# Kernel tuning notes

Measured on AMD Instinct MI355X. Metric: run time of the kernel, lower is better.

The kernel has to match this reference:

```python
import jax, jax.numpy as jnp
from jax import lax
import numpy as np

D_MODEL = 1024
BATCH = 4
SEQ = 4096
DEPTH = 4
DEC_BATCH = 8
DEC_SEQ = 8192

N_EVEN = (DEPTH + 1) // 2
N_ODD = DEPTH // 2
NORM_EPS = 1e-6
CHUNK = 64
Q_BLOCK = 128

GLA_HEADS = 4
GLA_DK = D_MODEL // 8
GLA_DV = D_MODEL // 4
GLA_LR = 16
GLA_GATE_NORM = 16.0
GLA_K_TOT = GLA_HEADS * GLA_DK
GLA_V_TOT = GLA_HEADS * GLA_DV

POOL_GROUPS = 4
POOL_WINDOWS = (2, 4, 8, 16)
POOL_DG = D_MODEL // 8
POOL_W = POOL_GROUPS * POOL_DG

MLA_HEADS = 8
MLA_NOPE = D_MODEL // 16
MLA_ROPE = D_MODEL // 32
MLA_DV = D_MODEL // 16
MLA_Q_LORA = 3 * D_MODEL // 8
MLA_KV_LORA = D_MODEL // 4
MLA_W = MLA_HEADS * MLA_DV
ROPE_THETA = 10000.0

ML_HEADS = 4
ML_DH = D_MODEL // 8
ML_W = ML_HEADS * ML_DH

E_SPLITS = (GLA_K_TOT, GLA_K_TOT, GLA_V_TOT, GLA_V_TOT, 2 * GLA_LR, POOL_W, POOL_W)
E_COLS = sum(E_SPLITS)
E_OUT = GLA_V_TOT + POOL_W
O_SPLITS = (MLA_Q_LORA, MLA_KV_LORA, MLA_ROPE, MLA_W, ML_W, ML_W, ML_W, ML_W, 4 * ML_HEADS, ML_W)
O_COLS = sum(O_SPLITS)
O_OUT = MLA_W + ML_W


F32 = jnp.float32


def rmsnorm(x, g):
    xf = x.astype(F32)
    y = xf * lax.rsqrt(jnp.mean(xf * xf, axis=-1, keepdims=True) + NORM_EPS) * g.astype(F32)
    return y.astype(x.dtype)


def head_rmsnorm(o, g):
    y = o * lax.rsqrt(jnp.mean(o * o, axis=-1, keepdims=True) + NORM_EPS) * g.astype(F32)
    B, H, S, d = y.shape
    return y.transpose(0, 2, 1, 3).reshape(B, S, H * d)


def split_cols(z, sizes):
    idx = [int(i) for i in np.cumsum(sizes)[:-1]]
    return jnp.split(z, idx, axis=-1)


def to_heads(t, n_heads):
    B, S, _ = t.shape
    return t.reshape(B, S, n_heads, -1).transpose(0, 2, 1, 3)


def flip_seq(t):
    return jnp.flip(t, axis=2)


def chunk_first(t):
    B, H, S = t.shape[:3]
    t = t.reshape(B, H, S // CHUNK, CHUNK, *t.shape[3:])
    return jnp.moveaxis(t, 2, 0)


def chunk_last(t):
    t = jnp.moveaxis(t, 0, 2)
    B, H, N, L = t.shape[:4]
    return t.reshape(B, H, N * L, *t.shape[4:])


def gla_scan(q, k, v, log_a, inclusive):
    B, H, S, dk = q.shape
    dv = v.shape[-1]
    mask = jnp.tril(jnp.ones((CHUNK, CHUNK), bool), 0 if inclusive else -1)

    def step(state, inp):
        qc, kc, vc, ac = inp
        b = jnp.cumsum(ac, axis=-2)
        b_last = b[..., -1:, :]
        qe = qc * jnp.exp(b)
        a = jnp.einsum('bhid,bhjd->bhij', qe, kc * jnp.exp(-b))
        a = jnp.where(mask, a, 0.0)
        o = jnp.einsum('bhij,bhjv->bhiv', a, vc) + jnp.einsum('bhid,bhdv->bhiv', qe, state)
        state = (jnp.exp(b_last)[..., 0, :, None] * state
                 + jnp.einsum('bhjd,bhjv->bhdv', kc * jnp.exp(b_last - b), vc))
        return state, o

    init = jnp.zeros((B, H, dk, dv), F32)
    _, o = lax.scan(step, init, (chunk_first(q), chunk_first(k), chunk_first(v), chunk_first(log_a)))
    return chunk_last(o)


def mlstm_scan(q, k, v, log_i, log_f, inclusive):
    B, H, S, dk = q.shape
    dv = v.shape[-1]
    mask = jnp.tril(jnp.ones((CHUNK, CHUNK), bool), 0 if inclusive else -1)

    def step(carry, inp):
        C, n, m = carry
        qc, kc, vc, li, lf = inp
        b = jnp.cumsum(lf, axis=-1)
        g = b[..., -1]
        d = jnp.where(mask, b[..., :, None] - b[..., None, :] + li[..., None, :], -jnp.inf)
        inter = b + m[..., None]
        m_t = jnp.maximum(inter, jnp.max(d, axis=-1))
        s = jnp.einsum('bhid,bhjd->bhij', qc, kc) * jnp.exp(d - m_t[..., None])
        e = jnp.exp(inter - m_t)
        num = jnp.einsum('bhij,bhjv->bhiv', s, vc) + e[..., None] * jnp.einsum('bhid,bhdv->bhiv', qc, C)
        den = jnp.sum(s, axis=-1) + e * jnp.einsum('bhid,bhd->bhi', qc, n)
        h = num / jnp.maximum(jnp.abs(den), jnp.exp(-m_t))[..., None]
        lw = g[..., None] - b + li
        m_new = jnp.maximum(g + m, jnp.max(lw, axis=-1))
        wk = jnp.exp(lw - m_new[..., None])
        decay = jnp.exp(g + m - m_new)
        C = decay[..., None, None] * C + jnp.einsum('bhj,bhjd,bhjv->bhdv', wk, kc, vc)
        n = decay[..., None] * n + jnp.einsum('bhj,bhjd->bhd', wk, kc)
        return (C, n, m_new), h

    init = (jnp.zeros((B, H, dk, dv), F32), jnp.zeros((B, H, dk), F32), jnp.zeros((B, H), F32))
    _, h = lax.scan(step, init, (chunk_first(q), chunk_first(k), chunk_first(v),
                                 chunk_first(log_i), chunk_first(log_f)))
    return chunk_last(h)


def multiscale_pool(u, pool_w, pool_scale):
    B, S, _ = u.shape
    ug = u.astype(F32).reshape(B, S, POOL_GROUPS, POOL_DG)
    cs = jnp.concatenate([jnp.zeros_like(ug[:, :1]), jnp.cumsum(ug, axis=1)], axis=1)
    pos = jnp.arange(S)
    outs = []
    for gi, w in enumerate(POOL_WINDOWS):
        lo = jnp.clip(pos - w // 2, 0, S)
        hi = jnp.clip(pos + w // 2, 0, S)
        csg = cs[:, :, gi]
        win_sum = jnp.take(csg, hi, axis=1) - jnp.take(csg, lo, axis=1)
        cnt = (hi - lo).astype(F32)[None, :, None]
        outs.append(win_sum / cnt - ug[:, :, gi])
    pooled = jnp.stack(outs, axis=2)
    mixed = jnp.einsum('bsgc,gcd->bsgd', pooled, pool_w.astype(F32)).reshape(B, S, POOL_W)
    return mixed * pool_scale.astype(F32)


def rope_tables(S):
    inv = ROPE_THETA ** (-jnp.arange(0, MLA_ROPE, 2, dtype=F32) / MLA_ROPE)
    ang = jnp.arange(S, dtype=F32)[:, None] * inv[None, :]
    return jnp.cos(ang), jnp.sin(ang)


def apply_rope(x, cos, sin):
    xf = x.astype(F32)
    x1, x2 = jnp.split(xf, 2, axis=-1)
    return jnp.concatenate([x1 * cos - x2 * sin, x2 * cos + x1 * sin], axis=-1).astype(x.dtype)


def mla_attention(q_nope, q_rope, k_nope, k_rope, v):
    B, S, H, _ = q_nope.shape
    scale = (MLA_NOPE + MLA_ROPE) ** -0.5
    nb = S // Q_BLOCK

    def blocks(t):
        return jnp.moveaxis(t.reshape(B, nb, Q_BLOCK, *t.shape[2:]), 1, 0)

    def attend(qs):
        qn, qr = qs
        s = (jnp.einsum('bqhd,bkhd->bhqk', qn, k_nope, preferred_element_type=F32)
             + jnp.einsum('bqhr,bkr->bhqk', qr, k_rope, preferred_element_type=F32)) * scale
        p = jax.nn.softmax(s, axis=-1)
        return jnp.einsum('bhqk,bkhd->bqhd', p.astype(v.dtype), v)

    o = lax.map(attend, (blocks(q_nope), blocks(q_rope)))
    return jnp.moveaxis(o, 0, 1).reshape(B, S, H * MLA_DV)


def even_layer(h, w_in, a_up, a_bias, gla_norm_g, pool_w, pool_scale, w_out):
    B, S, _ = h.shape
    z = h @ w_in
    q, k, v, gla_gate, a_lr, pool_u, pool_gate = split_cols(z, E_SPLITS)
    q = to_heads(q, GLA_HEADS).astype(F32) * GLA_DK ** -0.5
    k = to_heads(k, GLA_HEADS).astype(F32)
    v = to_heads(v, GLA_HEADS).astype(F32)
    lr_f, lr_b = jnp.split(a_lr, 2, axis=-1)
    log_a_f = jax.nn.log_sigmoid((lr_f @ a_up[0] + a_bias[0]).astype(F32)) / GLA_GATE_NORM
    log_a_b = jax.nn.log_sigmoid((lr_b @ a_up[1] + a_bias[1]).astype(F32)) / GLA_GATE_NORM
    log_a_f = to_heads(log_a_f, GLA_HEADS)
    log_a_b = to_heads(log_a_b, GLA_HEADS)
    o = (gla_scan(q, k, v, log_a_f, True)
         + flip_seq(gla_scan(flip_seq(q), flip_seq(k), flip_seq(v), flip_seq(log_a_b), False)))
    gla_out = head_rmsnorm(o, gla_norm_g).astype(h.dtype) * jax.nn.silu(gla_gate)
    pool_out = multiscale_pool(pool_u, pool_w, pool_scale).astype(h.dtype) * jax.nn.silu(pool_gate)
    return jnp.concatenate([gla_out, pool_out], axis=-1) @ w_out


def odd_layer(h, cos, sin, w_in, q_norm_g, q_up, kv_norm_g, kv_up, if_bias, ml_norm_g, w_out):
    B, S, _ = h.shape
    z = h @ w_in
    cq, ckv, k_rope, mla_gate, mq, mk, mv, mo, mif, ml_gate = split_cols(z, O_SPLITS)
    qh = (rmsnorm(cq, q_norm_g) @ q_up).reshape(B, S, MLA_HEADS, MLA_NOPE + MLA_ROPE)
    q_nope, q_rope = qh[..., :MLA_NOPE], qh[..., MLA_NOPE:]
    kvh = (rmsnorm(ckv, kv_norm_g) @ kv_up).reshape(B, S, MLA_HEADS, MLA_NOPE + MLA_DV)
    k_nope, v_mla = kvh[..., :MLA_NOPE], kvh[..., MLA_NOPE:]
    q_rope = apply_rope(q_rope, cos[:, None, :], sin[:, None, :])
    k_rope = apply_rope(k_rope, cos, sin)
    mla_out = mla_attention(q_nope, q_rope, k_nope, k_rope, v_mla) * jax.nn.silu(mla_gate)
    q = to_heads(mq, ML_HEADS).astype(F32)
    k = to_heads(mk, ML_HEADS).astype(F32) * ML_DH ** -0.5
    v = to_heads(mv, ML_HEADS).astype(F32)
    gates = (mif.astype(F32) + if_bias.astype(F32)).reshape(B, S, 4, ML_HEADS).transpose(2, 0, 3, 1)
    li_f, li_b = gates[0], gates[1]
    lf_f, lf_b = jax.nn.log_sigmoid(gates[2]), jax.nn.log_sigmoid(gates[3])
    hm = (mlstm_scan(q, k, v, li_f, lf_f, True)
          + flip_seq(mlstm_scan(flip_seq(q), flip_seq(k), flip_seq(v), flip_seq(li_b), flip_seq(lf_b), False)))
    ml_out = head_rmsnorm(hm, ml_norm_g) * jax.nn.sigmoid(mo.astype(F32))
    ml_out = ml_out.astype(h.dtype) * jax.nn.silu(ml_gate)
    return jnp.concatenate([mla_out.astype(h.dtype), ml_out], axis=-1) @ w_out


def trunk(x, norm_g, final_norm_g, e_w_in, e_gla_a_up, e_gla_a_bias, e_gla_norm_g, e_pool_w,
          e_pool_scale, e_w_out, o_w_in, o_q_norm_g, o_q_up, o_kv_norm_g, o_kv_up, o_if_bias,
          o_mlstm_norm_g, o_w_out):
    S = x.shape[1]
    cos, sin = rope_tables(S)
    for layer in range(DEPTH):
        h = rmsnorm(x, norm_g[layer])
        i = layer // 2
        if layer % 2 == 0:
            y = even_layer(h, e_w_in[i], e_gla_a_up[i], e_gla_a_bias[i], e_gla_norm_g[i],
                           e_pool_w[i], e_pool_scale[i], e_w_out[i])
        else:
            y = odd_layer(h, cos, sin, o_w_in[i], o_q_norm_g[i], o_q_up[i], o_kv_norm_g[i], o_kv_up[i],
                          o_if_bias[i], o_mlstm_norm_g[i], o_w_out[i])
        x = x + y.astype(x.dtype)
    return rmsnorm(x, final_norm_g)


def setup_inputs(seed: int = 0) -> dict:
    key = jax.random.key(seed)
    ks = jax.random.split(key, 24)
# ... rest of the reference not shown
```

## Files before the change

### kernel.hip

```cpp
#include <hip/hip_runtime.h>
#include <hip/hip_cooperative_groups.h>
#include <cstdio>
namespace cg = cooperative_groups;

#ifndef SINGLE_LAUNCH
#define SINGLE_LAUNCH 1
#endif
#ifndef PHMASK
#define PHMASK 0xFFFF
#endif
#define PH_ON(b) ((PHMASK >> (b)) & 1)
#ifndef PROBE_GEMM
#define PROBE_GEMM 0
#endif
#ifndef PROBE_ATTN
#define PROBE_ATTN 0
#endif
#ifndef PROBE_CHAIN
#define PROBE_CHAIN 0
#endif
#ifndef PROBE_A
#define PROBE_A 0
#endif
#ifndef PROBE_B
// ... 153 lines not shown
    if (n < 1664) return 384 + (n - 1408);
    if (n < 2176) return 672 + (n - 1664);
    if (n < 2688) return 1184 + (n - 2176);
    if (n < 3200) return 2720 + (n - 2688);
    if (n < 3712) return 3248 + (n - 3200);
    if (n < 3744) return 640 + (n - 3712);
    return 3232 + (n - 3744);
  }
  if (mode == 2) {
    if (n < 512) return (n >> 6) * 96 + (n & 63);
    const int r = n - 512;
    return (r >> 5) * 96 + 64 + (r & 31);
  }
  if (mode == 3) {
    if (n < 512) return (n >> 6) * 128 + (n & 63);
    const int r = n - 512;
    return (r >> 6) * 128 + 64 + (r & 63);
  }
  return n;
}

__device__ void prep_weight(const float* __restrict__ W, int K, int N, int Npad, const float* __restrict__ gsc,
                            bf16_t* __restrict__ out, char* smem, int mode = 0, int Nsrc_ = 0) {
  const int Nsrc = Nsrc_ ? Nsrc_ : N;
  const int tid = otid();
  float* sT = (float*)smem;
  const int tn = Npad >> 6, tk = K >> 6;
  for (int tile = blockIdx.x; tile < tn * tk; tile += gridDim.x) {
    const int n0 = (tile / tk) << 6, k0 = (tile % tk) << 6;
    __syncthreads();
#pragma unroll 4
    for (int i = 0; i < 16; ++i) {
      const int idx = tid + 256 * i;
      const int kk = idx >> 6, nn = idx & 63;
      float v = 0.f;
      if (n0 + nn < N) {
        v = W[(size_t)(k0 + kk) * Nsrc + colmap(mode, n0 + nn)];
        if (gsc) v *= gsc[k0 + kk];
      }
      sT[nn * 65 + kk] = v;
    }
    __syncthreads();
#pragma unroll 4
    for (int i = 0; i < 16; ++i) {
      const int idx = tid + 256 * i;
      const int nn = idx >> 6, kk = idx & 63;
      out[(size_t)(n0 + nn) * K + k0 + kk] = f2bf(sT[nn * 65 + kk]);
    }
  }
}

__device__ void phase_prep(const Params& p, char* smem) {
  long gtid = (long)blockIdx.x * 256 + otid();
  long gsize = (long)gridDim.x * 256;
  for (int l = 0; l < 2; ++l) {
    prep_weight(p.e_w_in + (long)l * DM * NE, DM, NE, NE_PAD, p.norm_g + (2 * l) * DM, p.WinE + (long)l * NE_PAD * DM, smem);
    prep_weight(p.o_w_in + (long)l * DM * 3760, DM, NO, NO_PAD, p.norm_g + (2 * l + 1) * DM, p.WinO + (long)l * NO_PAD * DM, smem, 1, 3760);
    prep_weight(p.e_w_out + (long)l * 1536 * DM, 1536, DM, DM, nullptr, p.WoutE + (long)l * DM * 1536, smem);
    prep_weight(p.o_w_out + (long)l * 1024 * DM, 1024, DM, DM, nullptr, p.WoutO + (long)l * DM * 1024, smem);
    prep_weight(p.o_q_up + (long)l * 384 * 768, 384, 768, 768, p.o_q_norm_g + l * 384, p.QupT + (long)l * 768 * 384, smem, 2);
    prep_weight(p.o_kv_up + (long)l * 256 * 1024, 256, 1024, 1024, p.o_kv_norm_g + l * 256, p.KVupT + (long)l * 1024 * 256, smem, 3);
    for (int gi = 0; gi < 4; ++gi)
      prep_weight(p.e_pool_w + (long)(l * 4 + gi) * 128 * 128, 128, 128, 128, nullptr, p.PoolWT + (long)(l * 4 + gi) * 128 * 128, smem);
    for (long idx = gtid; idx < 2 * 512 * 32; idx += gsize) {
      int r = (int)(idx & 31);
      int d = (int)((idx >> 5) & 511);
      int dir = (int)(idx >> 14);
      float v = (r < 16) ? p.e_a_up[((long)(l * 2 + dir) * 16 + r) * 512 + d] : 0.f;
      p.AupT[((long)(l * 2 + dir) * 512 + d) * 32 + r] = f2bf(v);
    }
  }
  if (gtid < 32) p.counters[gtid] = 0;
  {
    const int tid_ = otid();
    const int lane = tid_ & 63, w = tid_ >> 6;
    for (int tok = blockIdx.x * 4 + w; tok < T_TOK; tok += gridDim.x * 4) {
      const float* xp = xrow(p.x_prompt, p.x_sample, tok) + 16 * lane;
      float ssv = 0.f;
      unsigned pk[8];
#pragma unroll
      for (int i = 0; i < 4; ++i) {
        const f32x4 v = *(const f32x4*)(xp + 4 * i);
        ssv += v[0] * v[0] + v[1] * v[1] + v[2] * v[2] + v[3] * v[3];
        pk[2 * i] = pk2bf(v[0], v[1]);
        pk[2 * i + 1] = pk2bf(v[2], v[3]);
      }
      uint4 o0, o1;
      o0.x = pk[0]; o0.y = pk[1]; o0.z = pk[2]; o0.w = pk[3];
      o1.x = pk[4]; o1.y = pk[5]; o1.z = pk[6]; o1.w = pk[7];
      *(uint4*)(p.TMP + (size_t)tok * DM + 16 * lane) = o0;
      *(uint4*)(p.TMP + (size_t)tok * DM + 16 * lane + 8) = o1;
      ssv = wave_sum(ssv);
      if (lane < 8) p.SSQ[(size_t)tok * 8 + lane] = (lane == 0) ? ssv : 0.f;
    }
  }
}

constexpr int G_LD = 40;
constexpr int G_BUF = (128 + 256) * G_LD;

template <int AMODE, int NI, class Epi>
__device__ __forceinline__ void gemm_phase(int Mtiles, int Ntiles, int K, const bf16_t* __restrict__ Bt, const float* ssq, const float* unused_,
                           const bf16_t* A1, int ld1, int K1, const bf16_t* A2, int ld2, const Epi& epi, char* smem) {
  bf16_t* sbase = (bf16_t*)smem;
  float* sR = (float*)(smem + 70144);
  const int tid = otid(), lane = tid & 63, w = tid >> 6, c = lane & 15, g = lane >> 4;
  const int wm = w >> 1, wn = w & 1;
  const int nk = K / 32;
  const int xcd = blockIdx.x & 7, lb0 = blockIdx.x >> 3, nlb = gridDim.x >> 3;
  const int mper = Mtiles >> 3;
  for (int lt = lb0; lt < mper * Ntiles; lt += nlb) {
    const int mt = xcd * mper + lt / Ntiles, nt = lt % Ntiles;
    constexpr int BN = 32 * NI;
    const int m0 = mt * 128, n0 = nt * BN;
    f32x4 acc[4][NI];
#pragma unroll
    for (int i = 0; i < 4; ++i)
#pragma unroll
      for (int j = 0; j < NI; ++j) acc[i][j] = zero4();
    float ss[2] = {0.f, 0.f};
    bf16x8 ra0[2], ra1[2];
    bf16x8 rb0[NI / 2], rb1[NI / 2];
    const unsigned boff = (unsigned)(tid >> 2) * K + 8 * (tid & 3);
    const bf16_t* bbase = Bt + (size_t)n0 * K;
#define G_LOAD(RA, RB, KT)                                                                          \
  {                                                                                                 \
    const int k0_ = (KT) * 32;                                                                      \
    const bf16_t* base_;                                                                            \
    int ld_;                                                                                        \
    if (k0_ < K1) { base_ = A1 + (size_t)m0 * ld1 + k0_; ld_ = ld1; }                               \
    else { base_ = A2 + (size_t)m0 * ld2 + (k0_ - K1); ld_ = ld2; }                                 \
    _Pragma("unroll") for (int i = 0; i < 2; ++i)                                                   \
      RA[i] = *(const bf16x8*)(base_ + (unsigned)((tid >> 2) + 64 * i) * ld_ + 8 * (tid & 3));      \
    _Pragma("unroll") for (int i = 0; i < NI / 2; ++i)                                              \
      RB[i] = *(const bf16x8*)(bbase + k0_ + boff + (unsigned)(64 * i) * K);                        \
  }
#define G_STORE(RA, RB, BUF)                                                                        \
  {                                                                                                 \
    bf16_t* sA_ = sbase + (BUF) * G_BUF;                                                            \
    bf16_t* sB_ = sA_ + 128 * G_LD;                                                                 \
    _Pragma("unroll") for (int i = 0; i < 2; ++i) {                                                 \
      bf16x8 v = RA[i];                                                                             \
      if constexpr (AMODE == 2) {                                                                   \
        _Pragma("unroll") for (int e = 0; e < 8; ++e) {                                             \
          float f = bf2f((bf16_t)v[e]);                                                             \
          ss[i] += f * f;                                                                           \
        }                                                                                           \
      }                                                                                             \
      *(bf16x8*)(sA_ + ((tid >> 2) + 64 * i) * G_LD + 8 * (tid & 3)) = v;                           \
    }                                                                                               \
    _Pragma("unroll") for (int i = 0; i < NI / 2; ++i)                                              \
      *(bf16x8*)(sB_ + ((tid >> 2) + 64 * i) * G_LD + 8 * (tid & 3)) = RB[i];                       \
  }
#define G_COMPUTE(BUF)                                                                              \
  {                                                                                                 \
    const bf16_t* sA_ = sbase + (BUF) * G_BUF;                                                      \
    const bf16_t* sB_ = sA_ + 128 * G_LD;                                                           \
    bf16x8 af[4];                                                                                   \
    _Pragma("unroll") for (int mi = 0; mi < 4; ++mi)                                                \
      af[mi] = *(const bf16x8*)(sA_ + (wm * 64 + mi * 16 + c) * G_LD + g * 8);                      \
    bf16x8 bq[2];                                                                                   \
    bq[0] = *(const bf16x8*)(sB_ + (wn * (16 * NI) + c) * G_LD + g * 8);                            \
    _Pragma("unroll") for (int ni = 0; ni < NI; ++ni) {                                             \
      if (ni + 1 < NI)                                                                              \
        bq[(ni + 1) & 1] = *(const bf16x8*)(sB_ + (wn * (16 * NI) + (ni + 1) * 16 + c) * G_LD + g * 8); \
      _Pragma("unroll") for (int mi = 0; mi < 4; ++mi) acc[mi][ni] = mfma16(af[mi], bq[ni & 1], acc[mi][ni]); \
    }                                                                                               \
  }
    __syncthreads();
    if constexpr (AMODE == 3) {
      if (tid < 128) {
        const f32x4 p0 = *(const f32x4*)(ssq + (size_t)(m0 + tid) * 8);
        const f32x4 p1 = *(const f32x4*)(ssq + (size_t)(m0 + tid) * 8 + 4);
        const float sv = (p0[0] + p0[1]) + (p0[2] + p0[3]) + (p1[0] + p1[1]) + (p1[2] + p1[3]);
        sR[tid] = rsqrtf(sv * (1.f / 1024.f) + EPS);
      }
    }
    G_LOAD(ra0, rb0, 0)
    G_LOAD(ra1, rb1, 1)
    G_STORE(ra0, rb0, 0)
    __syncthreads();
    for (int kt = 0; kt < nk; kt += 2) {
      G_LOAD(ra0, rb0, min(kt + 2, nk - 1))
      G_COMPUTE(0)
      G_STORE(ra1, rb1, 1)
      __syncthreads();
      G_LOAD(ra1, rb1, min(kt + 3, nk - 1))
      G_COMPUTE(1)
      if (kt + 2 < nk) G_STORE(ra0, rb0, 0)
      __syncthreads();
    }
    if constexpr (AMODE == 2) {
#pragma unroll
      for (int i = 0; i < 2; ++i) {
        float sv = ss[i];
        sv += sxor(sv, 1, lane); sv += sxor(sv, 2, lane);
        if ((tid & 3) == 0) sR[(tid >> 2) + 64 * i] = rsqrtf(sv / (float)K + EPS);
      }
      __syncthreads();
    }
    if constexpr (Epi::staged) {
      bf16_t* sT = sbase;
      const float esc = epi.scale();
      const bool both = epi.both(n0);
#pragma unroll 1
      for (int pass = 0; pass < (both ? 2 : 1); ++pass) {
      const bool tr = both ? (pass == 1) : epi.transposed(n0);
      if (pass) __syncthreads();
      if (tr) {
#pragma unroll
        for (int mi = 0; mi < 4; ++mi) {
          const int row = wm * 64 + mi * 16 + 4 * g;
          const float r0 = sR[row] * esc, r1 = sR[row + 1] * esc, r2 = sR[row + 2] * esc, r3 = sR[row + 3] * esc;
#pragma unroll
          for (int ni = 0; ni < NI; ++ni) {
            uint2 o;
            o.x = pk2bf(acc[mi][ni][0] * r0, acc[mi][ni][1] * r1);
            o.y = pk2bf(acc[mi][ni][2] * r2, acc[mi][ni][3] * r3);
            *(uint2*)(sT + (wn * (16 * NI) + ni * 16 + c) * 136 + row) = o;
          }
        }
      } else {
#pragma unroll
        for (int mi = 0; mi < 4; ++mi) {
          const int row = wm * 64 + mi * 16 + 4 * g;
          const float r0 = sR[row] * esc, r1 = sR[row + 1] * esc, r2 = sR[row + 2] * esc, r3 = sR[row + 3] * esc;
#pragma unroll
          for (int ni = 0; ni < NI; ++ni) {
            bf16_t* d = sT + row * (BN + 8) + wn * (16 * NI) + ni * 16 + c;
            d[0] = f2bf(acc[mi][ni][0] * r0);
            d[BN + 8] = f2bf(acc[mi][ni][1] * r1);
            d[2 * (BN + 8)] = f2bf(acc[mi][ni][2] * r2);
            d[3 * (BN + 8)] = f2bf(acc[mi][ni][3] * r3);
          }
        }
      }
      if (pass == 0) epi.template direct<NI>(m0, n0, wm, wn, g, c, acc, sR);
      __syncthreads();
      if (tr) {
#pragma unroll 4
        for (int i = 0; i < 2 * NI; ++i) {
          const int id = tid + 256 * i;
          const int col = id >> 4, rc = id & 15;
          bf16x8 v = *(const bf16x8*)(sT + col * 136 + 8 * rc);
          epi.store_t(m0 + 8 * rc, n0 + col, v);
        }
      } else {
#pragma unroll 4
        for (int i = 0; i < 2 * NI; ++i) {
          const int id = tid + 256 * i;
          const int row = id / (4 * NI), cc = id % (4 * NI);
          const bf16_t* sp = sT + row * (BN + 8) + 8 * cc;
          bf16x8 v = *(const bf16x8*)sp;
          epi.store_n(m0 + row, n0 + 8 * cc, v, sp);
        }
      }
      }
    } else {
      float* sF = (float*)smem;
#pragma unroll 1
      for (int half = 0; half < 2; ++half) {
        if (half) __syncthreads();
        if (wm == half) {
#pragma unroll
          for (int mi = 0; mi < 4; ++mi)
#pragma unroll
            for (int ni = 0; ni < NI; ++ni)
#pragma unroll
              for (int j = 0; j < 4; ++j) sF[(mi * 16 + 4 * g + j) * 260 + wn * (16 * NI) + ni * 16 + c] = acc[mi][ni][j];
        }
        __syncthreads();
#pragma unroll 4
        for (int i = 0; i < 16; ++i) {
          const int row = w * 16 + i;
          const int tok = m0 + half * 64 + row;
          const int col = n0 + 4 * lane;
          const f32x4 a = *(const f32x4*)(sF + row * 260 + 4 * lane);
          const f32x4 xo = *(const f32x4*)(xrow(epi.xa, epi.xb, tok) + col);
          f32x4 xn;
          xn[0] = xo[0] + a[0]; xn[1] = xo[1] + a[1]; xn[2] = xo[2] + a[2]; xn[3] = xo[3] + a[3];
          float sv = xn[0] * xn[0] + xn[1] * xn[1] + xn[2] * xn[2] + xn[3] * xn[3];
          sv = wave_sum(sv);
          if (!epi.dry) {
            *(f32x4*)(epi.out + (size_t)tok * DM + col) = xn;
            if (epi.hb) {
              uint2 o;
              o.x = pk2bf(xn[0], xn[1]);
              o.y = pk2bf(xn[2], xn[3]);
              *(uint2*)(epi.hb + (size_t)tok * DM + col) = o;
            }
            if (lane == 0) epi.ssq[(size_t)tok * 8 + (n0 >> 8)] = sv;
          }
        }
      }
    }
  }
#undef G_LOAD
#undef G_STORE
#undef G_COMPUTE
}

__device__ __forceinline__ void rope_cs(int pos, int i, float& co, float& si) {
  float inv = exp2f(-(float)i * (13.287712379549449f / 16.f));
  float ang = (float)pos * inv;
  float n = rintf(ang * 0.15915494309189535f);
  float r = fmaf(-n, 6.28125f, ang);
  r = fmaf(-n, 0.0019353071795864769f, r);
  float rf = r * 0.15915494309189535f;
  si = __builtin_amdgcn_sinf(rf);
  co = __builtin_amdgcn_cosf(rf);
}

__device__ __forceinline__ void rope_chunk(int pos, int i0, bf16x8 x1, bf16x8 x2, bf16x8& o1, bf16x8& o2) {
#pragma unroll
  for (int e = 0; e < 8; ++e) {
    float co, si;
    rope_cs(pos, i0 + e, co, si);
    float a = bf2f((bf16_t)x1[e]), b = bf2f((bf16_t)x2[e]);
    o1[e] = (short)f2bf(a * co - b * si);
    o2[e] = (short)f2bf(b * co + a * si);
  }
}

struct EpiEvenIn {
  static constexpr bool staged = true;
  bf16_t *Qb, *Kt, *VtE, *Gb, *LRb, *PUb, *PGb;
  __device__ float scale() const { return 1.f; }
  __device__ bool transposed(int n0) const { return n0 >= 512 && n0 < 2048; }
  __device__ bool both(int n0) const { return false; }
  template <int NI> __device__ void direct(int m0, int n0, int wm, int wn, int g, int c, f32x4 (&acc)[4][NI], const float* sR) const {}
  __device__ void store_t(int tok8, int col, bf16x8 v) const {
    if (col < 1024) *(bf16x8*)(Kt + (size_t)(col - 512) * T_TOK + tok8) = v;
    else *(bf16x8*)(VtE + (size_t)(col - 1024) * T_TOK + tok8) = v;
  }
  __device__ void store_n(int tok, int col, bf16x8 v, const bf16_t* sp) const {
    bf16_t* d;
    if (col < 512) d = Qb + (size_t)tok * 512 + col;
    else if (col < 3072) d = Gb + (size_t)tok * 1024 + (col - 2048);
    else if (col < 3104) d = LRb + (size_t)tok * 32 + (col - 3072);
    else if (col < 3616) d = PUb + (size_t)tok * 512 + (col - 3104);
    else if (col < 4128) d = PGb + (size_t)tok * 512 + (col - 3616);
    else return;
    *(bf16x8*)d = v;
  }
};

struct EpiOddIn {
  static constexpr bool staged = true;
  bf16_t *CQb, *CKVb, *KRb, *MGb, *MQb, *MKb, *MKt, *MVt, *MOb, *MLGb;
  float* MIF;
  __device__ float scale() const { return 1.f; }
  __device__ bool transposed(int n0) const { return n0 < 512; }
  __device__ bool both(int n0) const { return n0 >= 512 && n0 < 1024; }
  template <int NI> __device__ void direct(int m0, int n0, int wm, int wn, int g, int c, f32x4 (&acc)[4][NI], const float* sR) const {
    if (n0 == 3584 && wn == 1) {
#pragma unroll
      for (int mi = 0; mi < 4; ++mi)
#pragma unroll
        for (int j = 0; j < 4; ++j) {
          const int row = wm * 64 + mi * 16 + 4 * g + j;
          MIF[(size_t)(m0 + row) * 16 + c] = acc[mi][2][j] * sR[row];
        }
    }
  }
  __device__ void store_t(int tok8, int col, bf16x8 v) const {
    if (col < 512) *(bf16x8*)(MVt + (size_t)col * T_TOK + tok8) = v;
    else *(bf16x8*)(MKt + (size_t)(col - 512) * T_TOK + tok8) = v;
  }
  __device__ void store_n(int tok, int col, bf16x8 v, const bf16_t* sp) const {
    bf16_t* d;
    if (col < 1024) d = MKb + (size_t)tok * 512 + (col - 512);
    else if (col < 1408) d = CQb + (size_t)tok * 384 + (col - 1024);
    else if (col < 1664) d = CKVb + (size_t)tok * 256 + (col - 1408);
    else if (col < 2176) d = MGb + (size_t)tok * 512 + (col - 1664);
    else if (col < 2688) d = MQb + (size_t)tok * 512 + (col - 2176);
    else if (col < 3200) d = MOb + (size_t)tok * 512 + (col - 2688);
    else if (col < 3712) d = MLGb + (size_t)tok * 512 + (col - 3200);
    else if (col < 3728) {
      bf16x8 x2 = *(const bf16x8*)(sp + 16);
      bf16x8 o1, o2;
      rope_chunk(seq_pos(tok), col - 3712, v, x2, o1, o2);
      *(bf16x8*)(KRb + (size_t)tok * 32 + (col - 3712)) = o1;
      *(bf16x8*)(KRb + (size_t)tok * 32 + 16 + (col - 3712)) = o2;
      return;
    } else return;
    *(bf16x8*)d = v;
  }
};

struct EpiQUp {
  static constexpr bool staged = true;
  bf16_t* Qa;
  __device__ float scale() const { return 0.10206207261596575f * 1.4426950408889634f; }
  __device__ bool transposed(int n0) const { return false; }
  __device__ bool both(int n0) const { return false; }
  template <int NI> __device__ void direct(int m0, int n0, int wm, int wn, int g, int c, f32x4 (&acc)[4][NI], const float* sR) const {}
  __device__ void store_t(int tok8, int col, bf16x8 v) const {}
  __device__ void store_n(int tok, int col, bf16x8 v, const bf16_t* sp) const {
    if (col < 512) {
      *(bf16x8*)(Qa + (size_t)tok * 768 + (col >> 6) * 96 + (col & 63)) = v;
    } else {
      const int r = col - 512, head = r >> 5, rr = r & 31;
      if (rr < 16) {
        bf16x8 x2 = *(const bf16x8*)(sp + 16);
        bf16x8 o1, o2;
        rope_chunk(seq_pos(tok), rr, v, x2, o1, o2);
        *(bf16x8*)(Qa + (size_t)tok * 768 + head * 96 + 64 + rr) = o1;
        *(bf16x8*)(Qa + (size_t)tok * 768 + head * 96 + 80 + rr) = o2;
      }
    }
  }
};

struct EpiKVUp {
  static constexpr bool staged = true;
  bf16_t *KNb, *VtA;
  __device__ float scale() const { return 1.f; }
  __device__ bool transposed(int n0) const { return n0 >= 512; }
  __device__ bool both(int n0) const { return false; }
  template <int NI> __device__ void direct(int m0, int n0, int wm, int wn, int g, int c, f32x4 (&acc)[4][NI], const float* sR) const {}
  __device__ void store_t(int tok8, int col, bf16x8 v) const { *(bf16x8*)(VtA + (size_t)(col - 512) * T_TOK + tok8) = v; }
  __device__ void store_n(int tok, int col, bf16x8 v, const bf16_t* sp) const { *(bf16x8*)(KNb + (size_t)tok * 512 + col) = v; }
// ... 424 lines not shown
    }
    __syncthreads();
  }
}

struct MlRegs {
  bf16x8 aq[4];
  bf16x8 vf[2];
  bf16x8 kf[2][2];
  f32x4 wk[2][2];
  f32x4 ebi, deni;
  float dec;
  unsigned numi[4];
};

template <int DIR>
__device__ __forceinline__ void ml_chain_load(const Params& p, int h, int sl, int tokc, int w, int c, int g, MlRegs& r) {
#pragma unroll
  for (int ks = 0; ks < 4; ++ks) r.aq[ks] = *(const bf16x8*)(p.MQb + (size_t)(tokc + 16 * w + c) * 512 + h * 128 + 32 * ks + 8 * g);
#pragma unroll
  for (int k2 = 0; k2 < 2; ++k2)
    r.vf[k2] = *(const bf16x8*)(p.MVt + (size_t)(h * 128 + sl * 16 + c) * T_TOK + tokc + 32 * k2 + 8 * g);
#pragma unroll
  for (int dt = 0; dt < 2; ++dt)
#pragma unroll
    for (int k2 = 0; k2 < 2; ++k2)
      r.kf[dt][k2] = *(const bf16x8*)(p.MKt + (size_t)(h * 128 + 32 * w + 16 * dt + c) * T_TOK + tokc + 32 * k2 + 8 * g);
  const size_t so = (size_t)(DIR * 4 + h) * T_TOK + tokc;
#pragma unroll
  for (int k2 = 0; k2 < 2; ++k2) {
    r.wk[k2][0] = *(const f32x4*)(p.WKg + so + 32 * k2 + 8 * g);
    r.wk[k2][1] = *(const f32x4*)(p.WKg + so + 32 * k2 + 8 * g + 4);
  }
  r.ebi = *(const f32x4*)(p.EBI + so + 16 * w + 4 * g);
  r.deni = *(const f32x4*)(p.DENI + so + 16 * w + 4 * g);
  r.dec = p.DEC[(DIR * 4 + h) * 1280 + (tokc >> 6)];
  const bf16_t* NUMI = DIR ? p.NUMIb : p.NUMIf;
#pragma unroll
  for (int j = 0; j < 4; ++j) r.numi[j] = NUMI[(size_t)(tokc + 16 * w + 4 * g + j) * 512 + h * 128 + sl * 16 + c];
}

template <int DIR>
__device__ __forceinline__ void ml_chain_compute(const Params& p, int h, int sl, int tokc, int lane, int w, int c, int g, const MlRegs& r,
                                                 f32x4 (&C)[2][2], bf16_t* sCt, bool dry) {
  bf16_t* NUMI = DIR ? p.NUMIb : p.NUMIf;
  unsigned numi[4];
#pragma unroll
  for (int j = 0; j < 4; ++j) numi[j] = r.numi[j];
#pragma unroll
  for (int vt = 0; vt < 2; ++vt)
#pragma unroll
    for (int dt = 0; dt < 2; ++dt)
#pragma unroll
      for (int j = 0; j < 4; ++j) sCt[(16 * vt + 4 * g + j) * 136 + 32 * w + 16 * dt + c] = f2bf(C[vt][dt][j]);
  bf16x8 vfw[2][2];
#pragma unroll
  for (int k2 = 0; k2 < 2; ++k2) {
    float wv[8];
#pragma unroll
    for (int e = 0; e < 4; ++e) { wv[e] = r.wk[k2][0][e]; wv[4 + e] = r.wk[k2][1][e]; }
#pragma unroll
    for (int e = 0; e < 8; ++e) vfw[0][k2][e] = (short)f2bf(bf2f((bf16_t)r.vf[k2][e]) * wv[e]);
#pragma unroll
    for (int e = 0; e < 8; ++e) vfw[1][k2][e] = (c == 0) ? (short)f2bf(wv[e]) : (short)0;
  }
  lds_barrier();
  f32x4 o2[2];
  o2[0] = zero4(); o2[1] = zero4();
#pragma unroll
  for (int ks = 0; ks < 4; ++ks)
#pragma unroll
    for (int vt = 0; vt < 2; ++vt) {
      bf16x8 cf = *(const bf16x8*)(sCt + (16 * vt + c) * 136 + 32 * ks + 8 * g);
      o2[vt] = mfma16(r.aq[ks], cf, o2[vt]);
    }
#pragma unroll
  for (int dt = 0; dt < 2; ++dt)
#pragma unroll
    for (int vt = 0; vt < 2; ++vt) {
      f32x4 a = C[vt][dt] * r.dec;
#pragma unroll
      for (int k2 = 0; k2 < 2; ++k2) a = mfma16(vfw[vt][k2], r.kf[dt][k2], a);
      C[vt][dt] = a;
    }
#pragma unroll
  for (int j = 0; j < 4; ++j) {
    const float e = r.ebi[j];
    float den = e * o2[1][j];
    den = dpp_f<0x150>(den) + r.deni[j];
    const float inv = 1.f / fmaxf(fabsf(den), 1.f);
    const float hv = (bf2f((bf16_t)numi[j]) + e * o2[0][j]) * inv;
    if (!dry) NUMI[(size_t)(tokc + 16 * w + 4 * g + j) * 512 + h * 128 + sl * 16 + c] = f2bf(hv);
  }
}

template <int DIR>
__device__ __forceinline__ void ml_chain_run(const Params& p, int h, int sl, int tok0, int N, int lane, int w, int c, int g, bf16_t* sCt0, bool dry) {
  bf16_t* sCt1 = sCt0 + 32 * 136;
  f32x4 C[2][2];
#pragma unroll
  for (int a = 0; a < 2; ++a)
#pragma unroll
    for (int b = 0; b < 2; ++b) C[a][b] = zero4();
  MlRegs r0, r1;
  ml_chain_load<DIR>(p, h, sl, tok0 + (DIR ? N - 1 : 0) * 64, w, c, g, r0);
  for (int n = 0; n < N; n += 2) {
    const int c0 = DIR ? N - 1 - n : n;
    const int c1 = DIR ? N - 2 - n : n + 1;
    const int n2 = min(n + 2, N - 1);
    const int c2 = DIR ? N - 1 - n2 : n2;
    ml_chain_load<DIR>(p, h, sl, tok0 + c1 * 64, w, c, g, r1);
    ml_chain_compute<DIR>(p, h, sl, tok0 + c0 * 64, lane, w, c, g, r0, C, sCt0, dry);
    ml_chain_load<DIR>(p, h, sl, tok0 + c2 * 64, w, c, g, r0);
    ml_chain_compute<DIR>(p, h, sl, tok0 + c1 * 64, lane, w, c, g, r1, C, sCt1, dry);
  }
}

__device__ void ml_chain_item(const Params& p, int li, int item, char* smem, bool dry = false) {
  const int tid = otid(), lane = tid & 63, w = tid >> 6, c = lane & 15, g = lane >> 4;
  int pair, within;
  if (item < 512) { const int r = item >> 3; pair = (item & 7) + 8 * (r >> 4); within = r & 15; }
  else { const int it = item - 512; const int r = it >> 3; pair = 32 + (it & 7) + 8 * (r >> 4); within = r & 15; }
  const int sl = within & 7, dir = within >> 3;
  const int s = pair < 32 ? 4 + (pair >> 2) : ((pair - 32) >> 2);
  const int h = pair & 3;
  const int tok0 = s < 4 ? s * 4096 : T_P + (s - 4) * 8192;
  const int N = (s < 4 ? 4096 : 8192) / 64;
  bf16_t* sCt0 = (bf16_t*)smem;
  __syncthreads();
  if (dir == 0) ml_chain_run<0>(p, h, sl, tok0, N, lane, w, c, g, sCt0, dry);
  else ml_chain_run<1>(p, h, sl, tok0, N, lane, w, c, g, sCt0, dry);
}

#define ATTN_GLOAD(KT)                                                                              \
  {                                                                                                 \
    const long kb = tok0 + (KT) * 64;                                                               \
    rk0 = *(const bf16x8*)(p.KNb + (kb + (tid >> 3)) * 512 + head * 64 + 8 * (tid & 7));            \
    rk1 = *(const bf16x8*)(p.KNb + (kb + 32 + (tid >> 3)) * 512 + head * 64 + 8 * (tid & 7));       \
    rkr = *(const bf16x8*)(p.KRb + (kb + (tid >> 2)) * 32 + 8 * (tid & 3));                          \
    rv0 = *(const bf16x8*)(p.VtA + (long)(head * 64 + (tid >> 3)) * T_TOK + kb + 8 * (tid & 7));     \
    rv1 = *(const bf16x8*)(p.VtA + (long)(head * 64 + 32 + (tid >> 3)) * T_TOK + kb + 8 * (tid & 7)); \
  }
__device__ void attn_item(const Params& p, int item, char* smem, bool dry = false) {
  const int tid = otid(), lane = tid & 63, w = tid >> 6, c = lane & 15, g = lane >> 4;
  int s, head, qb;
  {
    const int x = item / 320, t = item % 320;
    if (t < 256) { const int pair = x + 8 * (t >> 5); qb = t & 31; s = 4 + (pair >> 3); head = pair & 7; }
    else { const int t2 = t - 256; const int pair = x + 8 * (t2 >> 4); qb = t2 & 15; s = pair >> 3; head = pair & 7; }
  }
  const int tok0 = s < 4 ? s * 4096 : T_P + (s - 4) * 8192;
  const int len = s < 4 ? 4096 : 8192;
  const int nkv = len / 64;
  bf16_t* sK = (bf16_t*)smem;
  bf16_t* sVt = sK + 64 * 104;
  const int qrow0 = tok0 + qb * 256 + 64 * w;
  bf16_t* sQr = sVt + 64 * 72;
  bf16x8 qf[4][2];
#pragma unroll
  for (int nt = 0; nt < 4; ++nt) {
#pragma unroll
    for (int ks = 0; ks < 2; ++ks)
      qf[nt][ks] = *(const bf16x8*)(p.Qa + (long)(qrow0 + 16 * nt + c) * 768 + head * 96 + 32 * ks + 8 * g);
    bf16x8 qr = *(const bf16x8*)(p.Qa + (long)(qrow0 + 16 * nt + c) * 768 + head * 96 + 64 + 8 * g);
    *(bf16x8*)(sQr + ((w * 4 + nt) * 64 + lane) * 8) = qr;
  }
  f32x4 ot[4][4];
#pragma unroll
  for (int vt = 0; vt < 4; ++vt)
#pragma unroll
    for (int nt = 0; nt < 4; ++nt) ot[vt][nt] = zero4();
  float mrun[4] = {-64.f, -64.f, -64.f, -64.f}, lrun[4] = {0.f, 0.f, 0.f, 0.f};
  bf16x8 rk0, rk1, rkr, rv0, rv1;
  ATTN_GLOAD(0)
  for (int kt = 0; kt < nkv; ++kt) {
    __syncthreads();
    *(bf16x8*)(sK + (tid >> 3) * 104 + 8 * (tid & 7)) = rk0;
    *(bf16x8*)(sK + (32 + (tid >> 3)) * 104 + 8 * (tid & 7)) = rk1;
    *(bf16x8*)(sK + (tid >> 2) * 104 + 64 + 8 * (tid & 3)) = rkr;
    *(bf16x8*)(sVt + (tid >> 3) * 72 + 8 * (tid & 7)) = rv0;
    *(bf16x8*)(sVt + (32 + (tid >> 3)) * 72 + 8 * (tid & 7)) = rv1;
    __syncthreads();
    if (kt + 1 < nkv) ATTN_GLOAD(kt + 1)
#pragma unroll 1
    for (int half = 0; half < 2; ++half) {
      f32x4 st[2][4];
#pragma unroll
      for (int k4 = 0; k4 < 2; ++k4)
#pragma unroll
        for (int nt = 0; nt < 4; ++nt) {
          const float nm = -mrun[nt];
          f32x4 iv = {nm, nm, nm, nm};
          st[k4][nt] = iv;
        }
#pragma unroll
      for (int ks = 0; ks < 2; ++ks)
#pragma unroll
        for (int k4 = 0; k4 < 2; ++k4) {
          bf16x8 kf = *(const bf16x8*)(sK + (32 * half + 16 * k4 + c) * 104 + 32 * ks + 8 * g);
#pragma unroll
          for (int nt = 0; nt < 4; ++nt) st[k4][nt] = mfma16(kf, qf[nt][ks], st[k4][nt]);
        }
      {
        bf16x8 kr0 = *(const bf16x8*)(sK + (32 * half + c) * 104 + 64 + 8 * g);
        bf16x8 kr1 = *(const bf16x8*)(sK + (32 * half + 16 + c) * 104 + 64 + 8 * g);
#pragma unroll
        for (int nt = 0; nt < 4; ++nt) {
          bf16x8 qr = *(const bf16x8*)(sQr + ((w * 4 + nt) * 64 + lane) * 8);
          st[0][nt] = mfma16(kr0, qr, st[0][nt]);
          st[1][nt] = mfma16(kr1, qr, st[1][nt]);
        }
      }
      __builtin_amdgcn_sched_barrier(0);
      bf16x8 pb[4];
#pragma unroll
      for (int nt = 0; nt < 4; ++nt) {
        float mx = -1e30f;
#pragma unroll
        for (int k4 = 0; k4 < 2; ++k4)
#pragma unroll
          for (int j = 0; j < 4; ++j) mx = fmaxf(mx, st[k4][nt][j]);
        mx = rowmax4(mx);
        if (__builtin_amdgcn_ballot_w64(mx > 0.f) != 0ull) {
          const float d = fmaxf(mx, 0.f);
          const float alpha = __builtin_amdgcn_exp2f(-d);
          mrun[nt] += d;
          lrun[nt] *= alpha;
#pragma unroll
          for (int vt = 0; vt < 4; ++vt) ot[vt][nt] = ot[vt][nt] * alpha;
#pragma unroll
          for (int k4 = 0; k4 < 2; ++k4)
#pragma unroll
            for (int j = 0; j < 4; ++j) st[k4][nt][j] -= d;
        }
        float psum = 0.f;
#pragma unroll
        for (int k4 = 0; k4 < 2; ++k4)
#pragma unroll
          for (int j = 0; j < 4; ++j) {
            float pv = __builtin_amdgcn_exp2f(st[k4][nt][j]);
            st[k4][nt][j] = pv;
            psum += pv;
          }
        lrun[nt] += psum;
        typedef __attribute__((ext_vector_type(4))) unsigned u32x4;
        u32x4 pk;
        pk[0] = pk2bf(st[0][nt][0], st[0][nt][1]);
        pk[1] = pk2bf(st[0][nt][2], st[0][nt][3]);
        pk[2] = pk2bf(st[1][nt][0], st[1][nt][1]);
        pk[3] = pk2bf(st[1][nt][2], st[1][nt][3]);
        pb[nt] = __builtin_bit_cast(bf16x8, pk);
      }
      __builtin_amdgcn_sched_barrier(0);
#pragma unroll
      for (int vt = 0; vt < 4; ++vt) {
        us4 lo = *(const us4*)(sVt + (16 * vt + c) * 72 + 32 * half + 4 * g);
        us4 hi = *(const us4*)(sVt + (16 * vt + c) * 72 + 32 * half + 16 + 4 * g);
        bf16x8 av;
#pragma unroll
        for (int e = 0; e < 4; ++e) { av[e] = (short)lo[e]; av[4 + e] = (short)hi[e]; }
#pragma unroll
        for (int nt = 0; nt < 4; ++nt) ot[vt][nt] = mfma16(av, pb[nt], ot[vt][nt]);
      }
    }
  }
#pragma unroll
  for (int nt = 0; nt < 4; ++nt) {
    float lt = lrun[nt];
    lt += sxor(lt, 16, lane);
    lt += sxor(lt, 32, lane);
    const float inv = 1.f / lt;
    const long tok = qrow0 + 16 * nt + c;
#pragma unroll
    for (int vt = 0; vt < 4; ++vt) {
      bf16_t* gp = p.MGb + tok * 512 + head * 64 + 16 * vt + 4 * g;
      us4 gt = *(const us4*)gp;
      us4 o;
#pragma unroll
      for (int j = 0; j < 4; ++j) o[j] = f2bf(ot[vt][nt][j] * inv * siluf_(bf2f(gt[j])));
      if (!dry) *(us4*)gp = o;
    }
  }
}

__device__ void phase_gla_combine(const Params& p, int li, bool dry = false) {
  const int tid_ = otid(); const int lane = tid_ & 63, w = tid_ >> 6;
  for (int tok = blockIdx.x * 4 + w; tok < T_TOK; tok += gridDim.x * 4) {
    const bf16_t* tp = p.TMP + (long)tok * 1024 + 16 * lane;
    bf16_t* gp = p.Gb + (long)tok * 1024 + 16 * lane;
    bf16x8 o0 = *(const bf16x8*)tp, o1 = *(const bf16x8*)(tp + 8);
    bf16x8 g0 = *(const bf16x8*)gp, g1 = *(const bf16x8*)(gp + 8);
    float ov[16], gv[16];
#pragma unroll
    for (int e = 0; e < 8; ++e) {
      ov[e] = bf2f((bf16_t)o0[e]); ov[8 + e] = bf2f((bf16_t)o1[e]);
      gv[e] = bf2f((bf16_t)g0[e]); gv[8 + e] = bf2f((bf16_t)g1[e]);
    }
    float ss = 0.f;
#pragma unroll
    for (int e = 0; e < 16; ++e) ss += ov[e] * ov[e];
    ss += sxor(ss, 1, lane); ss += sxor(ss, 2, lane); ss += sxor(ss, 4, lane); ss += sxor(ss, 8, lane);
    const float rs = rsqrtf(ss * (1.f / 256.f) + EPS);
    const float* ng = p.e_gla_norm_g + li * 256 + ((16 * lane) & 255);
    bf16x8 r0, r1;
#pragma unroll
    for (int e = 0; e < 8; ++e) {
      r0[e] = (short)f2bf(ov[e] * rs * ng[e] * siluf_(gv[e]));
      r1[e] = (short)f2bf(ov[8 + e] * rs * ng[8 + e] * siluf_(gv[8 + e]));
    }
    if (!dry) { *(bf16x8*)gp = r0;
    *(bf16x8*)(gp + 8) = r1; }
  }
}

__device__ void phase_ml_combine(const Params& p, int li, bool dry = false) {
  const int tid_ = otid(); const int lane = tid_ & 63, w = tid_ >> 6;
  for (int tok = blockIdx.x * 4 + w; tok < T_TOK; tok += gridDim.x * 4) {
    const long off = (long)tok * 512 + 8 * lane;
    bf16x8 hv = *(const bf16x8*)(p.NUMIf + off);
    bf16x8 hb = *(const bf16x8*)(p.NUMIb + off);
    bf16x8 mo = *(const bf16x8*)(p.MOb + off);
    bf16x8 mg = *(const bf16x8*)(p.MLGb + off);
    float hf[8];
    float ss = 0.f;
#pragma unroll
    for (int e = 0; e < 8; ++e) { hf[e] = bf2f((bf16_t)hv[e]) + bf2f((bf16_t)hb[e]); ss += hf[e] * hf[e]; }
    ss += sxor(ss, 1, lane); ss += sxor(ss, 2, lane); ss += sxor(ss, 4, lane); ss += sxor(ss, 8, lane);
    const float rs = rsqrtf(ss * (1.f / 128.f) + EPS);
    const float* ng = p.o_ml_norm_g + li * 128 + ((8 * lane) & 127);
    bf16x8 r;
#pragma unroll
    for (int e = 0; e < 8; ++e)
      r[e] = (short)f2bf(hf[e] * rs * ng[e] * sigmoidf_(bf2f((bf16_t)mo[e])) * siluf_(bf2f((bf16_t)mg[e])));
    if (!dry) *(bf16x8*)(p.MLGb + off) = r;
  }
}

__device__ void phase_final(const Params& p, bool dry = false) {
  const int tid_ = otid(); const int lane = tid_ & 63, w = tid_ >> 6;
  for (int tok = blockIdx.x * 4 + w; tok < T_TOK; tok += gridDim.x * 4) {
    float* xp = p.out + (long)tok * DM;
    float4 v[4];
    float ss = 0.f;
#pragma unroll
    for (int i = 0; i < 4; ++i) {
      v[i] = *(const float4*)(xp + 4 * lane + 256 * i);
      ss += v[i].x * v[i].x + v[i].y * v[i].y + v[i].z * v[i].z + v[i].w * v[i].w;
    }
    ss = wave_sum(ss);
    const float rs = rsqrtf(ss * (1.f / 1024.f) + EPS);
#pragma unroll
    for (int i = 0; i < 4; ++i) {
      float4 gq = *(const float4*)(p.final_norm_g + 4 * lane + 256 * i);
      float4 o;
      o.x = v[i].x * rs * gq.x; o.y = v[i].y * rs * gq.y; o.z = v[i].z * rs * gq.z; o.w = v[i].w * rs * gq.w;
      if (!dry) *(float4*)(xp + 4 * lane + 256 * i) = o;
    }
  }
}

__device__ void run_phase(const Params& p, int ph, char* smem) {
  if (ph == 0) { if (PH_ON(0)) phase_prep(p, smem); return; }
  if (ph == NPHASE - 1) { if (PROBE_B) phase_final(p, true); if (PH_ON(11)) phase_final(p); return; }
  const int q = ph - 1;
  const int layer = (q < 5) ? 0 : (q < 12) ? 1 : (q < 17) ? 2 : 3;
  const int sub = (q < 5) ? q : (q < 12) ? q - 5 : (q < 17) ? q - 12 : q - 17;
  const int li = layer >> 1;
  const float* xa = (layer == 0) ? p.x_prompt : p.out;
  const float* xb = (layer == 0) ? p.x_sample : p.out + (long)T_P * DM;
  if ((layer & 1) == 0) {
    if (sub == 0) {
      EpiEvenIn e{p.Qb, p.Kt, p.VtE, p.Gb, p.LRb, p.PUb, p.PGb};
      if (PH_ON(1)) gemm_phase<3, 8>(T_TOK / 128, NE_PAD / 256, DM, p.WinE + (long)li * NE_PAD * DM, p.SSQ, nullptr, p.TMP, DM, DM, p.TMP, DM, e, smem);
    } else if (sub == 1) {
      for (int item = blockIdx.x; item < 5120; item += gridDim.x)
        if (PH_ON(2)) gla_intra_item(p, li, item, smem);
    } else if (sub == 2) {
      __shared__ int s_pitem;
      for (int item = blockIdx.x; item < 384; item += gridDim.x) { if (PH_ON(2)) gla_chain_item(p, li, item, smem, false); }
      for (;;) {
        __syncthreads();
        if (threadIdx.x == 0) s_pitem = atomicAdd(p.counters + 16 + li, 1);
        __syncthreads();
        const int item = s_pitem;
        if (item >= 5120) break;
        if (PH_ON(3)) pool_item(p, li, item, smem);
      }
    } else if (sub == 3) {
      if (PROBE_B) phase_gla_combine(p, li, true);
      if (PH_ON(4)) phase_gla_combine(p, li);
    } else {
      EpiOut e{xa, xb, p.out, false, p.NUMIf, p.SSQ};
      if (PH_ON(5)) gemm_phase<1, 8>(T_TOK / 128, DM / 256, 1536, p.WoutE + (long)li * DM * 1536, nullptr, nullptr, p.Gb, 1024, 1024, p.PGb, 512, e, smem);
    }
  } else {
    if (sub == 0) {
      EpiOddIn e{p.CQb, p.CKVb, p.KRb, p.MGb, p.MQb, p.MKb, p.MKt, p.MVt, p.MOb, p.MLGb, p.MIF};
      if (PH_ON(6)) gemm_phase<3, 8>(T_TOK / 128, NO_PAD / 256, DM, p.WinO + (long)li * NO_PAD * DM, p.SSQ, nullptr, p.NUMIf, DM, DM, p.NUMIf, DM, e, smem);
    } else if (sub == 1) {
      for (int rep = 0; rep < 1 + PROBE_A; ++rep)
      for (int item = blockIdx.x; item < 5120; item += gridDim.x)
        if (PH_ON(8)) ml_intra_item(p, li, item, smem);
    } else if (sub == 2) {
      for (int item = blockIdx.x; item < 768; item += gridDim.x)
        if (PH_ON(8)) ml_chain_item(p, li, item, smem, false);
    } else if (sub == 3) {
      if (PROBE_B) phase_ml_combine(p, li, true);
      if (PH_ON(10)) phase_ml_combine(p, li);
    } else if (sub == 4) {
      EpiQUp eq{p.Qa};
      if (PH_ON(7)) gemm_phase<2, 4>(T_TOK / 128, 768 / 128, 384, p.QupT + (long)li * 768 * 384, nullptr, nullptr, p.CQb, 384, 384, p.CQb, 384, eq, smem);
      EpiKVUp ek{p.KNb, p.VtA};
      if (PH_ON(7)) gemm_phase<2, 4>(T_TOK / 128, 1024 / 128, 256, p.KVupT + (long)li * 1024 * 256, nullptr, nullptr, p.CKVb, 256, 256, p.CKVb, 256, ek, smem);
    } else if (sub == 5) {
      __shared__ int s_item;
      for (;;) {
        __syncthreads();
        if (threadIdx.x == 0) s_item = atomicAdd(p.counters + li * 8 + (blockIdx.x & 7), 1);
// ... 121 lines not shown
```

Before: 15.31 ms.

## Double-buffer attention K/V in shared memory and transpose GEMM MFMA operands for vector epilogue

The attention loop now keeps two shared-memory K/V stages, so the next tile is written into the alternate buffer after compute and only one barrier is needed per iteration instead of two. Separately, the non-staged GEMM epilogue swaps the MFMA operand order so each lane holds four consecutive columns, which lets the fp32 tile be written to shared memory with one vector store instead of four scalar stores. The double buffer doubles K/V shared-memory use, which may reduce occupancy. The last iteration redundantly reloads the final tile.

New measurement: 15.41 ms. Within noise of the previous version (+0.6%).

```diff
diff --git a/kernel.hip b/kernel.hip
--- a/kernel.hip
+++ b/kernel.hip
@@ -329,7 +329,7 @@
     _Pragma("unroll") for (int i = 0; i < NI / 2; ++i)                                              \
       *(bf16x8*)(sB_ + ((tid >> 2) + 64 * i) * G_LD + 8 * (tid & 3)) = RB[i];                       \
   }
-#define G_COMPUTE(BUF)                                                                              \
+#define G_COMPUTE(BUF)     \
   {                                                                                                 \
     const bf16_t* sA_ = sbase + (BUF) * G_BUF;                                                      \
     const bf16_t* sB_ = sA_ + 128 * G_LD;                                                           \
@@ -341,7 +341,8 @@
     _Pragma("unroll") for (int ni = 0; ni < NI; ++ni) {                                             \
       if (ni + 1 < NI)                                                                              \
         bq[(ni + 1) & 1] = *(const bf16x8*)(sB_ + (wn * (16 * NI) + (ni + 1) * 16 + c) * G_LD + g * 8); \
-      _Pragma("unroll") for (int mi = 0; mi < 4; ++mi) acc[mi][ni] = mfma16(af[mi], bq[ni & 1], acc[mi][ni]); \
+      _Pragma("unroll") for (int mi = 0; mi < 4; ++mi)                                              \
+        acc[mi][ni] = (!Epi::staged) ? mfma16(bq[ni & 1], af[mi], acc[mi][ni]) : mfma16(af[mi], bq[ni & 1], acc[mi][ni]); \
     }                                                                                               \
   }
     __syncthreads();
@@ -442,9 +443,7 @@
 #pragma unroll
           for (int mi = 0; mi < 4; ++mi)
 #pragma unroll
-            for (int ni = 0; ni < NI; ++ni)
-#pragma unroll
-              for (int j = 0; j < 4; ++j) sF[(mi * 16 + 4 * g + j) * 260 + wn * (16 * NI) + ni * 16 + c] = acc[mi][ni][j];
+            for (int ni = 0; ni < NI; ++ni) *(f32x4*)(sF + (mi * 16 + c) * 260 + wn * (16 * NI) + ni * 16 + 4 * g) = acc[mi][ni];
         }
         __syncthreads();
 #pragma unroll 4
@@ -1175,10 +1174,10 @@
   const int tok0 = s < 4 ? s * 4096 : T_P + (s - 4) * 8192;
   const int len = s < 4 ? 4096 : 8192;
   const int nkv = len / 64;
-  bf16_t* sK = (bf16_t*)smem;
-  bf16_t* sVt = sK + 64 * 104;
+  constexpr int KV_STAGE = 64 * 104 + 64 * 72;
+  bf16_t* sKV = (bf16_t*)smem;
   const int qrow0 = tok0 + qb * 256 + 64 * w;
-  bf16_t* sQr = sVt + 64 * 72;
+  bf16_t* sQr = sKV + 2 * KV_STAGE;
   bf16x8 qf[4][2];
 #pragma unroll
   for (int nt = 0; nt < 4; ++nt) {
@@ -1195,16 +1194,24 @@
     for (int nt = 0; nt < 4; ++nt) ot[vt][nt] = zero4();
   float mrun[4] = {-64.f, -64.f, -64.f, -64.f}, lrun[4] = {0.f, 0.f, 0.f, 0.f};
   bf16x8 rk0, rk1, rkr, rv0, rv1;
+#define ATTN_LSTORE(STG)                                                                    \
+  {                                                                                         \
+    bf16_t* sK_ = sKV + (STG) * KV_STAGE;                                                   \
+    bf16_t* sVt_ = sK_ + 64 * 104;                                                          \
+    *(bf16x8*)(sK_ + (tid >> 3) * 104 + 8 * (tid & 7)) = rk0;                               \
+    *(bf16x8*)(sK_ + (32 + (tid >> 3)) * 104 + 8 * (tid & 7)) = rk1;                        \
+    *(bf16x8*)(sK_ + (tid >> 2) * 104 + 64 + 8 * (tid & 3)) = rkr;                          \
+    *(bf16x8*)(sVt_ + (tid >> 3) * 72 + 8 * (tid & 7)) = rv0;                               \
+    *(bf16x8*)(sVt_ + (32 + (tid >> 3)) * 72 + 8 * (tid & 7)) = rv1;                        \
+  }
   ATTN_GLOAD(0)
+  __syncthreads();
+  ATTN_LSTORE(0)
+  __syncthreads();
   for (int kt = 0; kt < nkv; ++kt) {
-    __syncthreads();
-    *(bf16x8*)(sK + (tid >> 3) * 104 + 8 * (tid & 7)) = rk0;
-    *(bf16x8*)(sK + (32 + (tid >> 3)) * 104 + 8 * (tid & 7)) = rk1;
-    *(bf16x8*)(sK + (tid >> 2) * 104 + 64 + 8 * (tid & 3)) = rkr;
-    *(bf16x8*)(sVt + (tid >> 3) * 72 + 8 * (tid & 7)) = rv0;
-    *(bf16x8*)(sVt + (32 + (tid >> 3)) * 72 + 8 * (tid & 7)) = rv1;
-    __syncthreads();
-    if (kt + 1 < nkv) ATTN_GLOAD(kt + 1)
+    const bf16_t* sK = sKV + (kt & 1) * KV_STAGE;
+    const bf16_t* sVt = sK + 64 * 104;
+    ATTN_GLOAD(min(kt + 1, nkv - 1))
 #pragma unroll 1
     for (int half = 0; half < 2; ++half) {
       f32x4 st[2][4];
@@ -1286,7 +1293,10 @@
         for (int nt = 0; nt < 4; ++nt) ot[vt][nt] = mfma16(av, pb[nt], ot[vt][nt]);
       }
     }
-  }
+    if (kt + 1 < nkv) ATTN_LSTORE((kt + 1) & 1)
+    __syncthreads();
+  }
+#undef ATTN_LSTORE
 #pragma unroll
   for (int nt = 0; nt < 4; ++nt) {
     float lt = lrun[nt];
```
